# Kernel optimization log

Measured on AMD Instinct MI355X. Metric: run time of the kernel, lower is better.

The kernel has to match this reference:

```python
"""Hybrid decoder layer stack: Hymba-style parallel head groups mixing RWKV-7 time mixing
and chunked gated DeltaNet, with 16 prepended learned meta tokens.

Inputs:
  x            (BATCH, SEQ, D_MODEL)  residual-stream input
  meta_tokens  (N_META, D_MODEL)      learned meta tokens prepended at positions 0..15
  per-layer parameters stacked on a leading DEPTH axis
Output:
  (BATCH, SEQ, D_MODEL) final-RMSNormed hidden states of the real tokens (meta tokens dropped)

Each layer: h <- h + W_out [ RWKV7(group A) * silu(gate_A) ; GatedDeltaNet(group B) * silu(gate_B) ],
where all group inputs come from ONE combined input projection of RMSNorm(h).
"""
import math
import jax
import jax.numpy as jnp
from jax import lax

D_MODEL = 2048
BATCH = 4
SEQ = 4096
DEPTH = 1

N_META = 16
MIX_WIDTH = D_MODEL
RW_WIDTH = MIX_WIDTH // 2
RW_HEAD = 64
RW_HEADS = RW_WIDTH // RW_HEAD
RW_LORA_W = 64
RW_LORA_A = 64
RW_GN_EPS = 64e-5
RW_SHIFT_COLS = 3 * RW_WIDTH + RW_LORA_W + RW_LORA_A
DN_WIDTH = MIX_WIDTH - RW_WIDTH
DN_HEAD = 128
DN_HEADS = DN_WIDTH // DN_HEAD
CONV_W = 4
CHUNK = 64
NORM_EPS = 1e-6
IN_COLS = RW_SHIFT_COLS + RW_WIDTH + 3 * DN_WIDTH + 2 * DN_HEADS + DN_WIDTH


def rms_norm(x, w, eps=NORM_EPS):
    xf = x.astype(jnp.float32)
    y = xf * lax.rsqrt(jnp.mean(xf * xf, axis=-1, keepdims=True) + eps)
    return (y * w.astype(jnp.float32)).astype(x.dtype)


def l2_normalize(x, eps=1e-6):
    return x * lax.rsqrt(jnp.sum(x * x, axis=-1, keepdims=True) + eps)


def token_shift(p, mu):
    prev = jnp.pad(p, ((0, 0), (1, 0), (0, 0)))[:, :-1]
    return p + (prev - p) * mu


def rwkv7_mix(p_shift, gate, w0, w2, a0, a2, k_k, k_a, r_k, gn_w, gn_b):
    """RWKV-7 time mixing. p_shift: (B,L,RW_SHIFT_COLS) token-shifted, gate: (B,L,RW_WIDTH)."""
    B, L, _ = p_shift.shape
    p_shift = p_shift.astype(jnp.float32)
    r, k, v, lw, la = jnp.split(
        p_shift, [RW_WIDTH, 2 * RW_WIDTH, 3 * RW_WIDTH, 3 * RW_WIDTH + RW_LORA_W], axis=-1)
    w_log = -jax.nn.softplus(-(w0 + jnp.tanh(lw) @ w2)) - 0.5
    decay = jnp.exp(-jnp.exp(w_log))
    a = jax.nn.sigmoid(a0 + la @ a2)
    hd = lambda t: t.reshape(B, L, RW_HEADS, RW_HEAD)
    kk = l2_normalize(hd(k * k_k))
    k = k * (1.0 + (a - 1.0) * k_a)
    rh, kh, vh, dh, ah = hd(r), hd(k), hd(v), hd(decay), hd(a)
    tm = lambda t: jnp.moveaxis(t, 1, 0)
    xs = (tm(rh), tm(dh), tm(kh), tm(vh), tm(kk), tm(kk * ah))

    def step(S, inp):
        r_t, w_t, k_t, v_t, kk_t, b_t = inp
        sa = jnp.einsum('bhvk,bhk->bhv', S, kk_t)
        S = (S * w_t[:, :, None, :] - sa[..., None] * b_t[:, :, None, :]
             + v_t[..., None] * k_t[:, :, None, :])
        y = jnp.einsum('bhvk,bhk->bhv', S, r_t)
        return S, y

    S0 = jnp.zeros((B, RW_HEADS, RW_HEAD, RW_HEAD), jnp.float32)
    _, y = lax.scan(step, S0, xs)
    y = jnp.moveaxis(y, 0, 1)
    mean = jnp.mean(y, axis=-1, keepdims=True)
    var = jnp.mean(jnp.square(y - mean), axis=-1, keepdims=True)
    y = ((y - mean) * lax.rsqrt(var + RW_GN_EPS)).reshape(B, L, RW_WIDTH) * gn_w + gn_b
    bonus = jnp.sum(rh * kh * hd(jnp.broadcast_to(r_k, r.shape)), axis=-1, keepdims=True) * vh
    y = y + bonus.reshape(B, L, RW_WIDTH)
    return y * jax.nn.silu(gate.astype(jnp.float32))


def causal_dwconv(u, w):
    C = u.shape[-1]
    return lax.conv_general_dilated(
        u, w[:, None, :], window_strides=(1,), padding=[(CONV_W - 1, 0)],
        dimension_numbers=('NWC', 'WIO', 'NWC'), feature_group_count=C)


def gated_delta_mix(qkv, b, alpha, z, conv_w, A_log, dt_bias, norm_w):
    """Chunked gated delta rule. qkv: (B,L,3*DN_WIDTH), b/alpha: (B,L,DN_HEADS), z: (B,L,DN_WIDTH)."""
    B, L, _ = qkv.shape
    f32 = jnp.float32
    qkv = jax.nn.silu(causal_dwconv(qkv.astype(f32), conv_w.astype(f32)))
    q, k, v = jnp.split(qkv, [DN_WIDTH, 2 * DN_WIDTH], axis=-1)
    hd = lambda t: t.reshape(B, L, DN_HEADS, DN_HEAD)
    q = l2_normalize(hd(q)) * (DN_HEAD ** -0.5)
    k = l2_normalize(hd(k))
    v = hd(v)
    beta = jax.nn.sigmoid(b.astype(f32))
    g = -jnp.exp(A_log) * jax.nn.softplus(alpha.astype(f32) + dt_bias)

    pad_f = (-N_META) % CHUNK
    pad_b = (-(L + pad_f)) % CHUNK
    Lp = L + pad_f + pad_b
    Nc = Lp // CHUNK
    pad4 = ((0, 0), (pad_f, pad_b), (0, 0), (0, 0))
    pad3 = ((0, 0), (pad_f, pad_b), (0, 0))
    ch4 = lambda t: jnp.transpose(jnp.pad(t, pad4), (0, 2, 1, 3)).reshape(B, DN_HEADS, Nc, CHUNK, DN_HEAD)
    ch3 = lambda t: jnp.transpose(jnp.pad(t, pad3), (0, 2, 1)).reshape(B, DN_HEADS, Nc, CHUNK)
    q, k, v = ch4(q), ch4(k), ch4(v)
    beta, g = ch3(beta), ch3(g)

    g = jnp.cumsum(g, axis=-1)
    k_beta = k * beta[..., None]
    v_beta = v * beta[..., None]
    tri_incl = jnp.tril(jnp.ones((CHUNK, CHUNK), bool))
    tri_strict = jnp.tril(jnp.ones((CHUNK, CHUNK), bool), -1)
    decay_mask = jnp.exp(jnp.where(tri_incl, g[..., :, None] - g[..., None, :], -jnp.inf))
    M = jnp.where(tri_strict, jnp.einsum('bhncd,bhnsd->bhncs', k_beta, k) * decay_mask, 0.0)
    eye = jnp.eye(CHUNK, dtype=f32)
    T = lax.linalg.triangular_solve(M + eye, jnp.broadcast_to(eye, M.shape),
                                    left_side=True, lower=True, unit_diagonal=True)
    u = jnp.einsum('bhncs,bhnsd->bhncd', T, v_beta)
    w = jnp.einsum('bhncs,bhnsd->bhncd', T, k_beta * jnp.exp(g)[..., None])
    attn = jnp.where(tri_incl, jnp.einsum('bhncd,bhnsd->bhncs', q, k) * decay_mask, 0.0)

    def chunk_step(S, inp):
        q_c, k_c, u_c, w_c, g_c, a_c = inp
        v_new = u_c - jnp.einsum('bhck,bhkv->bhcv', w_c, S)
        o = (jnp.einsum('bhck,bhkv->bhcv', q_c * jnp.exp(g_c)[..., None], S)
             + jnp.einsum('bhcs,bhsv->bhcv', a_c, v_new))
        g_last = g_c[..., -1]
        S = (S * jnp.exp(g_last)[..., None, None]
             + jnp.einsum('bhck,bhcv->bhkv', k_c * jnp.exp(g_last[..., None] - g_c)[..., None], v_new))
        return S, o

    cm = lambda t: jnp.moveaxis(t, 2, 0)
    S0 = jnp.zeros((B, DN_HEADS, DN_HEAD, DN_HEAD), f32)
    _, o = lax.scan(chunk_step, S0, (cm(q), cm(k), cm(u), cm(w), cm(g), cm(attn)))
    o = jnp.moveaxis(o, 0, 2).reshape(B, DN_HEADS, Lp, DN_HEAD)
    o = jnp.transpose(o, (0, 2, 1, 3))[:, pad_f:pad_f + L]
    o = o * lax.rsqrt(jnp.mean(o * o, axis=-1, keepdims=True) + NORM_EPS) * norm_w
    o = o * jax.nn.silu(hd(z.astype(f32)))
    return o.reshape(B, L, DN_WIDTH)


def hybrid_layer(h, norm_w, w_in, shift_mu, rw_w0, rw_w2, rw_a0, rw_a2, rw_k_k, rw_k_a,
                 rw_r_k, rw_gn_w, rw_gn_b, dn_conv_w, dn_A_log, dn_dt_bias, dn_norm_w, w_out):
    u = rms_norm(h, norm_w)
    p = u @ w_in
    s1 = RW_SHIFT_COLS
    s2 = s1 + RW_WIDTH
    s3 = s2 + 3 * DN_WIDTH
    s4 = s3 + DN_HEADS
    s5 = s4 + DN_HEADS
    rw_p, rw_gate, dn_qkv, dn_b, dn_a, dn_z = jnp.split(p, [s1, s2, s3, s4, s5], axis=-1)
    y_a = rwkv7_mix(token_shift(rw_p.astype(jnp.float32), shift_mu), rw_gate, rw_w0, rw_w2,
                    rw_a0, rw_a2, rw_k_k, rw_k_a, rw_r_k, rw_gn_w, rw_gn_b)
    y_b = gated_delta_mix(dn_qkv, dn_b, dn_a, dn_z, dn_conv_w, dn_A_log, dn_dt_bias, dn_norm_w)
    y = jnp.concatenate([y_a, y_b], axis=-1).astype(h.dtype)
    return h + y @ w_out


def setup_inputs(seed: int = 0) -> dict:
    key = jax.random.key(seed)
    ks = jax.random.split(key, 20)
    f32 = jnp.float32
    nrm = lambda k, shape, s: s * jax.random.normal(k, shape, f32)
    x = nrm(ks[0], (BATCH, SEQ, D_MODEL), 1.0)
    meta_tokens = nrm(ks[1], (N_META, D_MODEL), 1.0)
    norm_w = 1.0 + nrm(ks[2], (DEPTH, D_MODEL), 0.02)
    w_in = nrm(ks[3], (DEPTH, D_MODEL, IN_COLS), D_MODEL ** -0.5)
    rw_shift_mu = jax.random.uniform(ks[4], (DEPTH, RW_SHIFT_COLS), f32)
    rw_w0 = jax.random.uniform(ks[5], (DEPTH, RW_WIDTH), f32, -6.0, 1.0)
    rw_w2 = nrm(ks[6], (DEPTH, RW_LORA_W, RW_WIDTH), 0.3 * RW_LORA_W ** -0.5)
    rw_a0 = nrm(ks[7], (DEPTH, RW_WIDTH), 0.1)
    rw_a2 = nrm(ks[8], (DEPTH, RW_LORA_A, RW_WIDTH), 0.3 * RW_LORA_A ** -0.5)
    rw_k_k = 0.85 + nrm(ks[9], (DEPTH, RW_WIDTH), 0.05)
    rw_k_a = 1.0 + nrm(ks[10], (DEPTH, RW_WIDTH), 0.05)
    rw_r_k = nrm(ks[11], (DEPTH, RW_WIDTH), 0.1)
    rw_gn_w = 1.0 + nrm(ks[12], (DEPTH, RW_WIDTH), 0.02)
    rw_gn_b = nrm(ks[13], (DEPTH, RW_WIDTH), 0.02)
    dn_conv_w = nrm(ks[14], (DEPTH, CONV_W, 3 * DN_WIDTH), CONV_W ** -0.5)
    dn_A_log = jnp.log(jax.random.uniform(ks[15], (DEPTH, DN_HEADS), f32, 1.0, 16.0))
    dt = jnp.exp(jax.random.uniform(ks[16], (DEPTH, DN_HEADS), f32, math.log(1e-3), math.log(1e-1)))
    dn_dt_bias = dt + jnp.log(-jnp.expm1(-dt))
    dn_norm_w = 1.0 + nrm(ks[17], (DEPTH, DN_HEAD), 0.02)
    w_out = nrm(ks[18], (DEPTH, MIX_WIDTH, D_MODEL), MIX_WIDTH ** -0.5)
    final_norm_w = 1.0 + nrm(ks[19], (D_MODEL,), 0.02)
    return {"x": x, "meta_tokens": meta_tokens, "norm_w": norm_w, "w_in": w_in,
            "rw_shift_mu": rw_shift_mu, "rw_w0": rw_w0, "rw_w2": rw_w2, "rw_a0": rw_a0,
            "rw_a2": rw_a2, "rw_k_k": rw_k_k, "rw_k_a": rw_k_a, "rw_r_k": rw_r_k,
            "rw_gn_w": rw_gn_w, "rw_gn_b": rw_gn_b, "dn_conv_w": dn_conv_w,
            "dn_A_log": dn_A_log, "dn_dt_bias": dn_dt_bias, "dn_norm_w": dn_norm_w,
            "w_out": w_out, "final_norm_w": final_norm_w}


def reference(x, meta_tokens, norm_w, w_in, rw_shift_mu, rw_w0, rw_w2, rw_a0, rw_a2,
              rw_k_k, rw_k_a, rw_r_k, rw_gn_w, rw_gn_b, dn_conv_w, dn_A_log, dn_dt_bias,
              dn_norm_w, w_out, final_norm_w):
    B = x.shape[0]
    meta = jnp.broadcast_to(meta_tokens.astype(x.dtype)[None], (B, N_META, x.shape[-1]))
    h = jnp.concatenate([meta, x], axis=1)
    for l in range(DEPTH):
        h = hybrid_layer(h, norm_w[l], w_in[l], rw_shift_mu[l], rw_w0[l], rw_w2[l], rw_a0[l],
                         rw_a2[l], rw_k_k[l], rw_k_a[l], rw_r_k[l], rw_gn_w[l], rw_gn_b[l],
                         dn_conv_w[l], dn_A_log[l], dn_dt_bias[l], dn_norm_w[l], w_out[l])
    h = rms_norm(h, final_norm_w)
    return h[:, N_META:]
```

## Files before the change

kernel.hip:

```cpp
#include <hip/hip_runtime.h>
#include <hip/hip_cooperative_groups.h>
#include <cstdio>
#include <cstdint>
namespace cg = cooperative_groups;
#ifndef TESTMODE
#define TESTMODE 0
#endif

#define LAS __attribute__((address_space(3)))
typedef unsigned short bf16_t;
typedef short bf16x8 __attribute__((ext_vector_type(8)));
typedef float f32x4 __attribute__((ext_vector_type(4)));
typedef unsigned u32x2 __attribute__((ext_vector_type(2)));
typedef unsigned u32x4 __attribute__((ext_vector_type(4)));

constexpr int NB = 4, SEQ = 4096, NMETA = 16, LT = SEQ + NMETA, DM = 2048;
constexpr int NREAL = NB * SEQ;
constexpr int TOK = NB * LT;
constexpr int MP = 16640;
constexpr int NP = 8448;
constexpr int C_R = 0, C_K = 1024, C_V = 2048, C_G = 3072, C_Z = 4096, C_DQ = 5120, C_DK = 6144, C_DV = 7168;
constexpr int C_LW = 8192, C_LA = 8256, C_DB = 8320, C_DA = 8328;
constexpr int NCH = 65;
constexpr int LDS_BYTES = 147456;

constexpr size_t MiB = 1u << 20;
constexpr size_t WS_ROWSS = 500 * MiB;
constexpr size_t WS_BAR = 512 * 1024;
constexpr size_t WS_CNT = 512 * 1024 + 16384;
constexpr size_t WS_DNG = 256 * 1024;
constexpr size_t WS_WOUTT = 1 * MiB;
constexpr size_t WS_W2T = 9 * MiB;
constexpr size_t WS_A2T = 9 * MiB + 256 * 1024;
constexpr size_t WS_P = 10 * MiB;
constexpr size_t WS_U = 279 * MiB;
constexpr size_t WS_WINT = 344 * MiB;
constexpr size_t WS_DNP = 279 * MiB;
constexpr size_t WS_RWP = 426 * MiB;
constexpr size_t DNP_BLK = 73728;
constexpr size_t WS_END = 502 * MiB;

struct Params {
    const float* x; const float* meta; const float* norm_w; const float* w_in; const float* mu; const float* w0; const float* w2;
    const float* a0; const float* a2; const float* k_k; const float* k_a; const float* r_k; const float* gn_w; const float* gn_b;
    const float* conv_w; const float* A_log; const float* dt_bias; const float* dn_norm_w; const float* w_out; const float* fnorm_w;
    float* out; unsigned char* ws;
};

typedef float f32x2_t __attribute__((ext_vector_type(2)));
typedef __bf16 bf16x2_t __attribute__((ext_vector_type(2)));
__device__ __forceinline__ unsigned cvt_pk_bf16(float lo, float hi) { const f32x2_t v = {lo, hi}; return __builtin_bit_cast(unsigned, __builtin_convertvector(v, bf16x2_t)); }
__device__ __forceinline__ unsigned cvt_pk_bf16_asm(float lo, float hi) { unsigned r; asm volatile("v_cvt_pk_bf16_f32 %0, %1, %2" : "=v"(r) : "v"(lo), "v"(hi)); return r; }
__device__ __forceinline__ int opaque_tid() { int t = threadIdx.x; asm volatile("" : "+v"(t)); return t; }
__device__ __forceinline__ float bf_lo(unsigned w) { return __uint_as_float(w << 16); }
__device__ __forceinline__ float bf_hi(unsigned w) { return __uint_as_float(w & 0xffff0000u); }
__device__ __forceinline__ float bf2f(bf16_t b) { return __uint_as_float(((unsigned)b) << 16); }
__device__ __forceinline__ int rowof(int b, int tp) { return tp < NMETA ? NREAL + b * NMETA + tp : b * SEQ + tp - NMETA; }
__device__ __forceinline__ float sigmoidf_(float x) { return __builtin_amdgcn_rcpf(1.f + __expf(-x)); }
__device__ __forceinline__ float siluf_(float x) { return x * __builtin_amdgcn_rcpf(1.f + __expf(-x)); }
__device__ __forceinline__ float softplusf_(float x) { return fmaxf(x, 0.f) + log1pf(__expf(-fabsf(x))); }
__device__ __forceinline__ float dppf(float x, const int ctrl_sel) {
    int v = __float_as_int(x), r;
    if (ctrl_sel == 0) r = __builtin_amdgcn_update_dpp(0, v, 0xB1, 0xF, 0xF, false);
    else if (ctrl_sel == 1) r = __builtin_amdgcn_update_dpp(0, v, 0x4E, 0xF, 0xF, false);
    else if (ctrl_sel == 2) r = __builtin_amdgcn_update_dpp(0, v, 0x141, 0xF, 0xF, false);
    else r = __builtin_amdgcn_update_dpp(0, v, 0x140, 0xF, 0xF, false);
    return __int_as_float(r);
}
__device__ __forceinline__ float sum8(float x) { x += dppf(x, 0); x += dppf(x, 1); x += dppf(x, 2); return x; }
__device__ __forceinline__ float sum16(float x) { x = sum8(x); x += dppf(x, 3); return x; }
__device__ __forceinline__ bf16x8 ldfrag(const unsigned char* base, int ld_elems, int r0, int k0, int lane) {
    const int lo = ((lane & 15) * ld_elems + (lane >> 4) * 8) * 2;
    return *(const bf16x8*)(base + lo + (r0 * ld_elems + k0) * 2);
}
#define MFMA16(a, b, c) __builtin_amdgcn_mfma_f32_16x16x32_bf16((a), (b), (c), 0, 0, 0)

namespace pg8 {
#define PG8_LAS __attribute__((address_space(3)))
constexpr int BM = 256, BK = 64, HALF = 128, HTB = HALF * BK * 2, STAGE_BYTES = 8 * HTB, NXCD = 8, WGM = 8;
__host__ __device__ __forceinline__ int lds_byte(int r, int c) { const int st = (r >> 4) * 2 + (c >> 5), rr = r & 15, cc = c & 31, ob = rr * 64 + cc * 2; return st * 1024 + (ob ^ (((ob >> 9) & 1) << 5)); }
__host__ __device__ __forceinline__ void stage_rc(int b, int& R, int& C) { const int st = b / 1024, sb = b % 1024, swz = sb ^ (((sb >> 9) & 1) << 5); R = (st >> 1) * 16 + swz / 64; C = (st & 1) * 32 + (swz % 64) / 2; }
__host__ __device__ __forceinline__ int perm32(int rho) { const int n = rho >> 4, i = rho & 15; return 8 * (i >> 2) + 4 * n + (i & 3); }
struct Unit { int pm, pn; };
struct Gemm { const bf16_t* A; const bf16_t* Bt; int M, N, K, lda; };
struct StaticOrder {
    int nM, nN, nwg, G, c;
    __host__ __device__ void init(int M, int N, int G_, int c_) { nM = M / BM; nN = N / BM; nwg = nM * nN; G = G_; c = c_; }
    __host__ __device__ bool next(int i, Unit& u) const {
        const long L = (long)i * G + c; if (L >= nwg) return false;
        int wgid = (int)L; { const int q = nwg / NXCD, r = nwg % NXCD, xcd = wgid % NXCD, off = wgid / NXCD; wgid = (xcd < r ? xcd * (q + 1) : r * (q + 1) + (xcd - r) * q) + off; }
        const int nig = WGM * nN, gid = wgid / nig, fm = gid * WGM, gsz = (nM - fm) < WGM ? (nM - fm) : WGM;
        u.pm = fm + ((wgid % nig) % gsz); u.pn = (wgid % nig) / gsz; return true;
    }
    __device__ __forceinline__ void a_ready(const Unit&) const {}
    __device__ __forceinline__ void done(const Unit&) const {}
};
struct EpiBf16 {
    static constexpr bool PERM = true;
    bf16_t* O; int ldc;
    __device__ __forceinline__ void operator()(const f32x4 (&acc)[2][2][4][2], const Unit& u, int wr, int wc, int fr, int fq) const {
        const int row0 = u.pm * BM + wr * 64 + fr; const int col0 = u.pn * BM + wc * 32 + 8 * fq;
#pragma unroll
        for (int ai = 0; ai < 2; ++ai)
#pragma unroll
            for (int m = 0; m < 4; ++m) { bf16_t* rowp = O + (size_t)(row0 + ai * HALF + m * 16) * ldc + col0;
#pragma unroll
                for (int bj = 0; bj < 2; ++bj) { const f32x4 v0 = acc[ai][bj][m][0], v1 = acc[ai][bj][m][1];
                    u32x4 w; w.x = cvt_pk_bf16_asm(v0[0], v0[1]); w.y = cvt_pk_bf16_asm(v0[2], v0[3]); w.z = cvt_pk_bf16_asm(v1[0], v1[1]); w.w = cvt_pk_bf16_asm(v1[2], v1[3]);
                    *(u32x4*)(rowp + bj * HALF) = w; } }
    }
};
struct EpiResid {
    static constexpr bool PERM = false;
    const float* base; float* out; int ldc; float* rowss;
    __device__ __forceinline__ void operator()(const f32x4 (&acc)[2][2][4][2], const Unit& u, int wr, int wc, int fr, int fq) const {
        const int row0 = u.pm * BM + wr * 64 + fr, col0 = u.pn * BM + wc * 32 + 4 * fq;
#pragma unroll
        for (int ai = 0; ai < 2; ++ai)
#pragma unroll
            for (int m = 0; m < 4; ++m) { const int row = row0 + ai * HALF + m * 16; const size_t off = (size_t)row * ldc + col0; float ss = 0.f;
#pragma unroll
                for (int bj = 0; bj < 2; ++bj)
#pragma unroll
                    for (int n = 0; n < 2; ++n) { const f32x4 bs = *(const f32x4*)(base + off + bj * HALF + n * 16); const f32x4 v = bs + acc[ai][bj][m][n];
                        *(f32x4*)(out + off + bj * HALF + n * 16) = v; ss += v[0] * v[0] + v[1] * v[1] + v[2] * v[2] + v[3] * v[3]; }
                ss += __shfl_xor(ss, 16); ss += __shfl_xor(ss, 32);
                if (fq == 0) rowss[(size_t)row * 32 + u.pn * 4 + wc] = ss; }
    }
};

struct EpiResidNorm {
    static constexpr bool PERM = false;
    const float* base; float* out; int ldc; float* rowss; unsigned* cnt; const float* fw;
    __device__ __forceinline__ void operator()(f32x4 (&acc)[2][2][4][2], const Unit& u, int wr, int wc, int fr, int fq) const {
        const int row0 = u.pm * BM + wr * 64 + fr, col0 = u.pn * BM + wc * 32 + 4 * fq;
#pragma unroll
        for (int ai = 0; ai < 2; ++ai)
#pragma unroll
            for (int m = 0; m < 4; ++m) { const int row = row0 + ai * HALF + m * 16; const size_t off = (size_t)row * ldc + col0; float ss = 0.f;
#pragma unroll
                for (int bj = 0; bj < 2; ++bj)
#pragma unroll
                    for (int n = 0; n < 2; ++n) { const f32x4 bs = *(const f32x4*)(base + off + bj * HALF + n * 16); const f32x4 v = bs + acc[ai][bj][m][n];
                        acc[ai][bj][m][n] = v; ss += v[0] * v[0] + v[1] * v[1] + v[2] * v[2] + v[3] * v[3]; }
                ss += __shfl_xor(ss, 16); ss += __shfl_xor(ss, 32);
                if (fq == 0) __hip_atomic_store(rowss + (size_t)row * 32 + u.pn * 4 + wc, ss, __ATOMIC_RELAXED, __HIP_MEMORY_SCOPE_AGENT); }
        asm volatile("s_waitcnt vmcnt(0)" ::: "memory");
        unsigned* c = cnt + (u.pm * 2 + wr) * 64;
        if ((threadIdx.x & 63) == 0) (void)__hip_atomic_fetch_add(c, 1u, __ATOMIC_RELAXED, __HIP_MEMORY_SCOPE_AGENT);
        {   unsigned spins = 0;
            while ((unsigned)__builtin_amdgcn_readfirstlane((int)__hip_atomic_load(c, __ATOMIC_RELAXED, __HIP_MEMORY_SCOPE_AGENT)) < 32u) { __builtin_amdgcn_s_sleep(2); if (++spins > (1u << 22)) break; } }
        __builtin_amdgcn_fence(__ATOMIC_ACQUIRE, "agent");
        asm volatile("s_waitcnt vmcnt(0)" ::: "memory");
        f32x4 fwv[2][2];
#pragma unroll
        for (int bj = 0; bj < 2; ++bj)
#pragma unroll
            for (int n = 0; n < 2; ++n) fwv[bj][n] = *(const f32x4*)(fw + col0 + bj * HALF + n * 16);
#pragma unroll
        for (int ai = 0; ai < 2; ++ai)
#pragma unroll
            for (int m = 0; m < 4; ++m) { const int row = row0 + ai * HALF + m * 16; const size_t off = (size_t)row * ldc + col0;
                const f32x4 p0 = *(const f32x4*)(rowss + (size_t)row * 32 + fq * 8), p1 = *(const f32x4*)(rowss + (size_t)row * 32 + fq * 8 + 4);
                float t = ((p0[0] + p0[1]) + (p0[2] + p0[3])) + ((p1[0] + p1[1]) + (p1[2] + p1[3]));
                t += __shfl_xor(t, 16); t += __shfl_xor(t, 32);
                const float sc = rsqrtf(t * (1.f / 2048.f) + 1e-6f);
#pragma unroll
                for (int bj = 0; bj < 2; ++bj)
#pragma unroll
                    for (int n = 0; n < 2; ++n) { const f32x4 v = acc[ai][bj][m][n], w = fwv[bj][n];
                        *(f32x4*)(out + off + bj * HALF + n * 16) = (f32x4){v[0] * sc * w[0], v[1] * sc * w[1], v[2] * sc * w[2], v[3] * sc * w[3]}; } }
    }
};
struct PanelOrder {
    int c;
    __device__ bool next(int i, Unit& u) const { if (i >= 2) return false; const int x = c & 7, y = c >> 3; u.pm = 32 * i + 4 * x + (y >> 3); u.pn = y & 7; return true; }
    __device__ __forceinline__ void a_ready(const Unit&) const {}
    __device__ __forceinline__ void done(const Unit&) const {}
};

template <class Epi, class Sched, bool ALIGN_EPI = false, bool SP2 = false>
__device__ __forceinline__ void gemm_phase(PG8_LAS unsigned char* lds, const Gemm g, const Sched& S, const Epi& E) {
    const int tid = opaque_tid(), wid = __builtin_amdgcn_readfirstlane(tid >> 6), lane = tid & 63, wr = wid >> 2, wc = wid & 3, fr = lane & 15, fq = lane >> 4;
    const int K = g.K, nt = K / BK, lda = g.lda;
    unsigned voffA[2], voffB[2];
#pragma unroll
    for (int i = 0; i < 2; ++i) { int R, C; stage_rc(tid * 16 + i * 8192, R, C); const int Rb = Epi::PERM ? ((R & ~31) + perm32(R & 31)) : R;
        voffA[i] = (unsigned)(R * lda + C) * 2u; voffB[i] = (unsigned)(Rb * K + C) * 2u; }
    const size_t kstep = (size_t)(BK * 2);
    const size_t hstepA = (size_t)HALF * lda * 2, hstepB = (size_t)HALF * K * 2;
    const size_t tstepA = 2 * hstepA, tstepB = 2 * hstepB;
    const unsigned ldsw = (unsigned)wid * 1024u;
    const int aoff = lds_byte(wr * 64 + fr, fq * 8), boff = lds_byte(wc * 32 + fr, fq * 8);
#define PG8_SA(b, h) (((b) * 2 + (h)) * HTB)
#define PG8_SB(b, h) ((4 + (b) * 2 + (h)) * HTB)
#define PG8_STAGE(bufoff, gbase, voff) do { _Pragma("unroll") for (int _i = 0; _i < 2; ++_i) \
        __builtin_amdgcn_global_load_lds((const unsigned*)((const char*)(gbase) + (voff)[_i]), (PG8_LAS unsigned*)(lds + (bufoff) + ldsw + _i * 8192), 16, 0, 0); } while (0)
#define PG8_LDA(dst, b, h) do { _Pragma("unroll") for (int m = 0; m < 4; ++m) _Pragma("unroll") for (int k = 0; k < 2; ++k) dst[m][k] = *(const PG8_LAS bf16x8*)(lds + PG8_SA(b, h) + aoff + m * 2048 + k * 1024); } while (0)
#define PG8_LDB(dst, b, h) do { _Pragma("unroll") for (int n = 0; n < 2; ++n) _Pragma("unroll") for (int k = 0; k < 2; ++k) dst[n][k] = *(const PG8_LAS bf16x8*)(lds + PG8_SB(b, h) + boff + n * 2048 + k * 1024); } while (0)
#define PG8_MMA(ai, bj, At, Bt) do { __builtin_amdgcn_s_setprio(1); _Pragma("unroll") for (int m = 0; m < 4; ++m) _Pragma("unroll") for (int n = 0; n < 2; ++n) _Pragma("unroll") for (int k = 0; k < 2; ++k) \
        acc[ai][bj][m][n] = __builtin_amdgcn_mfma_f32_16x16x32_bf16(Bt[n][k], At[m][k], acc[ai][bj][m][n], 0, 0, 0); __builtin_amdgcn_s_setprio(0); } while (0)
#define PG8_WAIT_V(n) asm volatile("s_waitcnt vmcnt(" #n ")" ::: "memory")
#define PG8_WAIT_L(n) asm volatile("s_waitcnt lgkmcnt(" #n ")" ::: "memory")
#define PG8_BAR __builtin_amdgcn_s_barrier()
#define PG8_SCHED __builtin_amdgcn_sched_barrier(0)
    Unit cur, nxt; int ui = 0;
    if (!S.next(0, cur)) return;
    f32x4 acc[2][2][4][2];
#pragma unroll
    for (int a = 0; a < 2; ++a)
#pragma unroll
        for (int b = 0; b < 2; ++b)
#pragma unroll
            for (int m = 0; m < 4; ++m)
#pragma unroll
                for (int n = 0; n < 2; ++n) acc[a][b][m][n] = (f32x4){0.f, 0.f, 0.f, 0.f};
    bf16x8 At[4][2], B0[2][2], B1[2][2];
    const char* cA = (const char*)g.A + (size_t)cur.pm * tstepA; const char* cB = (const char*)g.Bt + (size_t)cur.pn * tstepB;
    S.a_ready(cur);
    if constexpr (SP2) {
        PG8_STAGE(PG8_SB(0, 0), cB, voffB); PG8_STAGE(PG8_SB(0, 1), cB + hstepB, voffB); PG8_STAGE(PG8_SA(0, 0), cA, voffA); PG8_STAGE(PG8_SA(0, 1), cA + hstepA, voffA);
        if (wr == 1) PG8_BAR;
        PG8_WAIT_V(2); PG8_BAR;
        PG8_STAGE(PG8_SB(1, 0), cB + kstep, voffB); PG8_STAGE(PG8_SA(1, 0), cA + kstep, voffA); PG8_STAGE(PG8_SB(1, 1), cB + hstepB + kstep, voffB);
        PG8_WAIT_V(6); PG8_BAR;
    } else {
    PG8_STAGE(PG8_SB(0, 0), cB, voffB); PG8_STAGE(PG8_SA(0, 0), cA, voffA); PG8_STAGE(PG8_SB(0, 1), cB + hstepB, voffB); PG8_STAGE(PG8_SA(0, 1), cA + hstepA, voffA);
    if (wr == 1) PG8_BAR;
    PG8_WAIT_V(4); PG8_BAR;
    PG8_STAGE(PG8_SB(1, 0), cB + kstep, voffB); PG8_STAGE(PG8_SA(1, 0), cA + kstep, voffA); PG8_STAGE(PG8_SB(1, 1), cB + hstepB + kstep, voffB);
    PG8_WAIT_V(6); PG8_BAR;
    }
    for (;;) {
        const bool has_next = S.next(ui + 1, nxt);
        const char* nA = has_next ? (const char*)g.A + (size_t)nxt.pm * tstepA : cA; const char* nB = has_next ? (const char*)g.Bt + (size_t)nxt.pn * tstepB : cB;
        for (int t = 0; t < nt; t += 2) {
            const bool last = (t == nt - 2);
            const char* a1 = cA + (size_t)(t + 1) * kstep;
            const char* a2 = last ? nA : cA + (size_t)(t + 2) * kstep; const char* b2 = last ? nB : cB + (size_t)(t + 2) * kstep;
            const char* a3 = a2 + kstep; const char* b3 = b2 + kstep;
            if (last && has_next) S.a_ready(nxt);
            if constexpr (SP2) {
            PG8_LDB(B0, 0, 0); PG8_LDB(B1, 0, 1); PG8_SCHED; PG8_LDA(At, 0, 0); PG8_STAGE(PG8_SA(1, 1), a1 + hstepA, voffA);
            PG8_WAIT_V(8); PG8_WAIT_L(0); PG8_BAR; PG8_MMA(0, 0, At, B0); PG8_MMA(0, 1, At, B1); PG8_BAR; PG8_SCHED;
            PG8_LDA(At, 0, 1); PG8_STAGE(PG8_SB(0, 0), b2, voffB); PG8_STAGE(PG8_SB(0, 1), b2 + hstepB, voffB); PG8_STAGE(PG8_SA(0, 0), a2, voffA);
            PG8_WAIT_V(8); PG8_WAIT_L(0); PG8_BAR; PG8_MMA(1, 0, At, B0); PG8_MMA(1, 1, At, B1); PG8_BAR; PG8_SCHED;
            PG8_LDB(B0, 1, 0); PG8_LDB(B1, 1, 1); PG8_SCHED; PG8_LDA(At, 1, 0); PG8_STAGE(PG8_SA(0, 1), a2 + hstepA, voffA);
            PG8_WAIT_V(8); PG8_WAIT_L(0); PG8_BAR; PG8_MMA(0, 0, At, B0); PG8_MMA(0, 1, At, B1); PG8_BAR; PG8_SCHED;
            PG8_LDA(At, 1, 1); PG8_STAGE(PG8_SB(1, 0), b3, voffB); PG8_STAGE(PG8_SB(1, 1), b3 + hstepB, voffB); PG8_STAGE(PG8_SA(1, 0), a3, voffA);
            PG8_WAIT_V(8); PG8_WAIT_L(0); PG8_BAR; PG8_MMA(1, 0, At, B0); PG8_MMA(1, 1, At, B1); PG8_BAR; PG8_SCHED;
            } else {
            PG8_LDB(B0, 0, 0); PG8_SCHED; PG8_LDA(At, 0, 0); PG8_STAGE(PG8_SA(1, 1), a1 + hstepA, voffA);
            PG8_WAIT_L(8); PG8_BAR; PG8_WAIT_L(0); PG8_MMA(0, 0, At, B0); PG8_BAR; PG8_SCHED;
            PG8_LDB(B1, 0, 1); PG8_STAGE(PG8_SB(0, 0), b2, voffB);
            PG8_BAR; PG8_WAIT_L(0); PG8_MMA(0, 1, At, B1); PG8_BAR;
            PG8_LDA(At, 0, 1); PG8_STAGE(PG8_SA(0, 0), a2, voffA);
            PG8_BAR; PG8_WAIT_L(0); PG8_MMA(1, 0, At, B0); PG8_BAR; PG8_SCHED;
            PG8_STAGE(PG8_SB(0, 1), b2 + hstepB, voffB);
            PG8_WAIT_V(6); PG8_BAR; PG8_MMA(1, 1, At, B1); PG8_BAR;
            PG8_LDB(B0, 1, 0); PG8_SCHED; PG8_LDA(At, 1, 0); PG8_STAGE(PG8_SA(0, 1), a2 + hstepA, voffA);
            PG8_WAIT_L(8); PG8_BAR; PG8_WAIT_L(0); PG8_MMA(0, 0, At, B0); PG8_BAR; PG8_SCHED;
            PG8_LDB(B1, 1, 1); PG8_STAGE(PG8_SB(1, 0), b3, voffB);
            PG8_BAR; PG8_WAIT_L(0); PG8_MMA(0, 1, At, B1); PG8_BAR;
            PG8_LDA(At, 1, 1); PG8_STAGE(PG8_SA(1, 0), a3, voffA);
            PG8_BAR; PG8_WAIT_L(0); PG8_MMA(1, 0, At, B0); PG8_BAR; PG8_SCHED;
            PG8_STAGE(PG8_SB(1, 1), b3 + hstepB, voffB);
            PG8_WAIT_V(6); PG8_BAR; PG8_MMA(1, 1, At, B1); PG8_BAR;
            }
        }
        if constexpr (ALIGN_EPI) { if (wr == 0) PG8_BAR; }
        E(acc, cur, wr, wc, fr, fq); S.done(cur);
        if (!has_next) break;
#pragma unroll
        for (int a = 0; a < 2; ++a)
#pragma unroll
            for (int b = 0; b < 2; ++b)
#pragma unroll
                for (int m = 0; m < 4; ++m)
#pragma unroll
                    for (int n = 0; n < 2; ++n) acc[a][b][m][n] = (f32x4){0.f, 0.f, 0.f, 0.f};
        cur = nxt; cA = nA; cB = nB; ++ui;
        if constexpr (ALIGN_EPI) { if (wr == 1) PG8_BAR; }
    }
    PG8_WAIT_V(0);
    if constexpr (!ALIGN_EPI) { if (wr == 0) PG8_BAR; }
    PG8_BAR;
#undef PG8_SA
#undef PG8_SB
#undef PG8_STAGE
#undef PG8_LDA
#undef PG8_LDB
#undef PG8_MMA
#undef PG8_WAIT_V
#undef PG8_WAIT_L
#undef PG8_BAR
#undef PG8_SCHED
}
}

__device__ __forceinline__ int refcol_win(int j) {
    if (j < 3072) return j;
    if (j < 4096) return 3200 + (j - 3072);
    if (j < 5120) return 7312 + (j - 4096);
    if (j < 8192) return 4224 + (j - 5120);
    if (j < 8320) return 3072 + (j - 8192);
    if (j < 8336) return 7296 + (j - 8320);
    return -1;
}
struct TJob { const float* src; bf16_t* dst; int src_ld, dst_ld, j0, k0, K; bool winmap; };
__device__ __forceinline__ TJob p0_decode(const Params& p, int job) {
    constexpr int J_WIN = (NP / 64) * 16, J_WOUT = (DM / 64) * 16, J_L = 16;
    TJob t;
    if (job < J_WIN) { t.src = p.w_in; t.src_ld = 8336; t.dst = (bf16_t*)(p.ws + WS_WINT); t.dst_ld = DM; t.j0 = (job >> 4) * 64; t.k0 = (job & 15) * 128; t.K = DM; t.winmap = true; }
    else if (job < J_WIN + J_WOUT) { const int q = job - J_WIN; t.src = p.w_out; t.src_ld = DM; t.dst = (bf16_t*)(p.ws + WS_WOUTT); t.dst_ld = DM; t.j0 = (q >> 4) * 64; t.k0 = (q & 15) * 128; t.K = DM; t.winmap = false; }
    else if (job < J_WIN + J_WOUT + J_L) { const int q = job - J_WIN - J_WOUT; t.src = p.w2; t.src_ld = 1024; t.dst = (bf16_t*)(p.ws + WS_W2T); t.dst_ld = 64; t.j0 = q * 64; t.k0 = 0; t.K = 64; t.winmap = false; }
    else { const int q = job - J_WIN - J_WOUT - J_L; t.src = p.a2; t.src_ld = 1024; t.dst = (bf16_t*)(p.ws + WS_A2T); t.dst_ld = 64; t.j0 = q * 64; t.k0 = 0; t.K = 64; t.winmap = false; }
    return t;
}
__device__ __forceinline__ void p0_load(const TJob& t, int tid, float (&v)[16]) {
    const int jj = tid & 63, j = t.j0 + jj; const int rc = t.winmap ? refcol_win(j) : j;
#pragma unroll
    for (int i = 0; i < 16; ++i) { const int k = t.k0 + i * 8 + (tid >> 6); v[i] = (rc >= 0 && k < t.K) ? t.src[(size_t)k * t.src_ld + rc] : 0.f; }
}
__device__ __forceinline__ void phase0(const Params& p, unsigned char* lds) {
    float* tile = (float*)lds;
    const int tid = opaque_tid(), G = gridDim.x, bid = blockIdx.x;
    constexpr int NJ = (NP / 64) * 16 + (DM / 64) * 16 + 32;
    {
        float v[16]; int job = bid;
// ... 691 lines not shown
        bf16x8 gbd[2][2], gkd[2][2];
#pragma unroll
        for (int q = 0; q < 2; ++q) { const int kt = half * 2 + q;
            gbd[q][0] = ldfrag(sBd, 72, kt * 16, 0, lane); gbd[q][1] = ldfrag(sBd, 72, kt * 16, 32, lane);
            gkd[q][0] = ldfrag(sKd, 72, kt * 16, 0, lane); gkd[q][1] = ldfrag(sKd, 72, kt * 16, 32, lane); }
        const f32x4 zero4 = {0.f, 0.f, 0.f, 0.f};
#pragma unroll
        for (int q = 0; q < 2; ++q) { const int tt = half * 2 + q;
            const bf16x8 ab0 = ldfrag(sAb, 72, tt * 16, 0, lane), ab1 = ldfrag(sAb, 72, tt * 16, 32, lane), ak0 = ldfrag(sAk, 72, tt * 16, 0, lane), ak1 = ldfrag(sAk, 72, tt * 16, 32, lane);
            f32x4 aq = MFMA16(gp1a, ab0, zero4), a1 = MFMA16(ak0, gva, zero4), a2 = MFMA16(ab0, gp2a, zero4);
            aq = MFMA16(gp1b, ab1, aq); a1 = MFMA16(ak1, gvb, a1); a2 = MFMA16(ab1, gp2b, a2);
            const int t = tt * 16 + l15, k0 = c * 16 + quad * 4;
            const u32x2 rw = *(const u32x2*)(sRho + (t * 72 + k0) * 2);
            f32x4 ovq = {bf_lo(rw.x) - aq[0], bf_hi(rw.x) - aq[1], bf_lo(rw.y) - aq[2], bf_hi(rw.y) - aq[3]};
            *(u32x2*)(gQ + t * 64 + k0) = PACK4(ovq);
            f32x4 ovy = a1 - a2;
            *(u32x2*)(gY0 + ((tt * 4 + c) * 64 + lane) * 4) = PACK4(ovy); }
#pragma unroll
        for (int q = 0; q < 2; ++q) { const int kt = half * 2 + q;
            f32x4 af = MFMA16(gp1a, gbd[q][0], zero4), a1 = MFMA16(gkd[q][0], gva, zero4), a2 = MFMA16(gbd[q][0], gp2a, zero4);
            af = MFMA16(gp1b, gbd[q][1], af); a1 = MFMA16(gkd[q][1], gvb, a1); a2 = MFMA16(gbd[q][1], gp2b, a2);
            f32x4 ovf = {-af[0], -af[1], -af[2], -af[3]};
            *(u32x2*)(gF + (kt * 16 + l15) * 64 + c * 16 + quad * 4) = PACK4(ovf);
            f32x4 ovs = a1 - a2;
            *(u32x2*)(gS0 + ((kt * 4 + c) * 64 + lane) * 4) = PACK4(ovs); }
    }
    __syncthreads();
}

struct RwSet { u32x4 pq, pf; u32x2 py[4], ps[4]; float wc1; u32x4 cv, qv, gt; float bsc; };
__device__ __forceinline__ void rw_fetch(const Params& p, RwSet& s, int bh, int n, int b, int chn, int tid, int wave, int lane, int quad) {
    const bf16_t* P = (const bf16_t*)(p.ws + WS_P);
    const unsigned char* blk = rwp_ptr(p, bh * NCH + n);
    const int w4 = wave & 3;
    s.pq = *(const u32x4*)(blk + tid * 16); s.pf = *(const u32x4*)(blk + 8192 + tid * 16);
#pragma unroll
    for (int i = 0; i < 4; ++i) { s.py[i] = *(const u32x2*)(blk + 16384 + (((i * 4 + w4) * 64 + lane) * 8)); s.ps[i] = *(const u32x2*)(blk + 24576 + (((i * 4 + w4) * 64 + lane) * 8)); }
    s.wc1 = ((const float*)(blk + 32768))[tid & 63];
    const int tp = n * 64 + (tid >> 3) - 48, tpc = tp < 0 ? 0 : tp, tpp = tp < 1 ? 0 : tp - 1;
    const bf16_t* rowp = P + (size_t)rowof(b, tpc) * NP + chn;
    s.cv = *(const u32x4*)(rowp + C_V); s.gt = *(const u32x4*)(rowp + C_G); s.bsc = ((const float*)(blk + 33024))[tid >> 3];
    s.qv = *(const u32x4*)(P + (size_t)rowof(b, tpp) * NP + chn + C_V);
    if (tp < 1) s.qv = (u32x4){0u, 0u, 0u, 0u};
}
__device__ __forceinline__ void rw_chunk(const Params& p, RwSet& s, f32x4 (&S)[4], int bh, int n, int b, int chn, int tid, int wave, int lane, int l15, int quad,
                                         unsigned char* Ql, unsigned char* Fl, unsigned char* St, float* Yl, const float* Cst) {
    bf16_t* P = (bf16_t*)(p.ws + WS_P);
    const int pt = tid >> 3, pc8 = (tid & 7) * 8;
    __syncthreads();
    *(u32x4*)(Ql + ((tid >> 3) * 72 + (tid & 7) * 8) * 2) = s.pq; *(u32x4*)(Fl + ((tid >> 3) * 72 + (tid & 7) * 8) * 2) = s.pf;
    f32x4 y[4], sadd[4];
#pragma unroll
    for (int i = 0; i < 4; ++i) { y[i] = (f32x4){bf_lo(s.py[i].x), bf_hi(s.py[i].x), bf_lo(s.py[i].y), bf_hi(s.py[i].y)};
        sadd[i] = (f32x4){bf_lo(s.ps[i].x), bf_hi(s.ps[i].x), bf_lo(s.ps[i].y), bf_hi(s.ps[i].y)}; }
    float* WCl = Yl + 64 * 68 + 192;
    if (tid < 64) WCl[tid] = s.wc1;
    const u32x4 cv = s.cv, qv = s.qv, gt = s.gt; const float bsc = s.bsc;
    const int tp = n * 64 + pt - 48; const bool valid = tp >= 0;
    __syncthreads();
    if (n + 2 < NCH) rw_fetch(p, s, bh, n + 2, b, chn, tid, wave, lane, quad);
    if (wave < 4) {
#pragma unroll
        for (int kt = 0; kt < 4; ++kt) *(u32x2*)(St + (l15 * 72 + kt * 16 + quad * 4) * 2) = PACK4(S[kt]);
        asm volatile("s_waitcnt lgkmcnt(0)" ::: "memory");
        const bf16x8 sf0 = ldfrag(St, 72, 0, 0, lane), sf1 = ldfrag(St, 72, 0, 32, lane);
        bf16x8 fq[4][2], ff[4][2];
#pragma unroll
        for (int i = 0; i < 4; ++i) { ff[i][0] = ldfrag(Fl, 72, i * 16, 0, lane); ff[i][1] = ldfrag(Fl, 72, i * 16, 32, lane); }
#pragma unroll
        for (int i = 0; i < 4; ++i) { fq[i][0] = ldfrag(Ql, 72, i * 16, 0, lane); fq[i][1] = ldfrag(Ql, 72, i * 16, 32, lane); }
        f32x4 sn[4];
#pragma unroll
        for (int kt = 0; kt < 4; ++kt) sn[kt] = S[kt] * *(const f32x4*)(WCl + kt * 16 + quad * 4) + sadd[kt];
#pragma unroll
        for (int kt = 0; kt < 4; ++kt) sn[kt] = MFMA16(ff[kt][0], sf0, sn[kt]);
#pragma unroll
        for (int kt = 0; kt < 4; ++kt) S[kt] = MFMA16(ff[kt][1], sf1, sn[kt]);
#pragma unroll
        for (int ct = 0; ct < 4; ++ct) y[ct] = MFMA16(fq[ct][0], sf0, y[ct]);
#pragma unroll
        for (int ct = 0; ct < 4; ++ct) y[ct] = MFMA16(fq[ct][1], sf1, y[ct]);
#pragma unroll
        for (int ct = 0; ct < 4; ++ct)
#pragma unroll
            for (int j = 0; j < 4; ++j) Yl[(ct * 16 + quad * 4 + j) * 68 + wave * 16 + l15] = y[ct][j];
    }
    __syncthreads();
    {
        const f32x4 y0 = *(const f32x4*)(Yl + pt * 68 + pc8), y1 = *(const f32x4*)(Yl + pt * 68 + pc8 + 4);
        float yv[8] = {y0[0], y0[1], y0[2], y0[3], y1[0], y1[1], y1[2], y1[3]};
        float sm = 0.f;
#pragma unroll
        for (int e = 0; e < 8; ++e) sm += yv[e];
        sm = sum8(sm); const float mean = sm * (1.f / 64.f);
        float sq = 0.f;
#pragma unroll
        for (int e = 0; e < 8; ++e) { yv[e] -= mean; sq += yv[e] * yv[e]; }
        sq = sum8(sq); const float rstd = rsqrtf(sq * (1.f / 64.f) + 64e-5f);
        float ov[8], muv[8], gw[8], gb[8];
#pragma unroll
        for (int e = 0; e < 8; ++e) { muv[e] = Cst[pc8 + e]; gw[e] = Cst[64 + pc8 + e]; gb[e] = Cst[128 + pc8 + e]; }
#pragma unroll
        for (int e = 0; e < 4; ++e) {
            const float c0 = bf_lo(cv[e]), c1 = bf_hi(cv[e]);
            const float v0 = c0 + (bf_lo(qv[e]) - c0) * muv[2 * e], v1 = c1 + (bf_hi(qv[e]) - c1) * muv[2 * e + 1];
            ov[2 * e] = (yv[2 * e] * rstd * gw[2 * e] + gb[2 * e] + bsc * v0) * siluf_(bf_lo(gt[e]));
            ov[2 * e + 1] = (yv[2 * e + 1] * rstd * gw[2 * e + 1] + gb[2 * e + 1] + bsc * v1) * siluf_(bf_hi(gt[e])); }
        if (valid) { u32x4 w; w.x = cvt_pk_bf16(ov[0], ov[1]); w.y = cvt_pk_bf16(ov[2], ov[3]); w.z = cvt_pk_bf16(ov[4], ov[5]); w.w = cvt_pk_bf16(ov[6], ov[7]);
            *(u32x4*)(P + (size_t)rowof(b, tp) * NP + chn + C_G) = w; }
    }
}
__device__ __forceinline__ void rw_scan(const Params& p, int bh, unsigned char* lds) {
    const int b = bh >> 4, h = bh & 15, tid = opaque_tid(), lane = tid & 63, wave = tid >> 6, l15 = lane & 15, quad = lane >> 4;
    unsigned char* Ql = lds; unsigned char* Fl = lds + 9216;
    unsigned char* St = lds + 18432 + (wave & 3) * 2304;
    float* Yl = (float*)(lds + 27648);
    f32x4 S[4];
#pragma unroll
    for (int i = 0; i < 4; ++i) S[i] = (f32x4){0.f, 0.f, 0.f, 0.f};
    const int chn = h * 64 + (tid & 7) * 8;
    float* Cst = (float*)(lds + 45056);
    if (tid < 64) { Cst[tid] = p.mu[C_V + h * 64 + tid]; Cst[64 + tid] = p.gn_w[h * 64 + tid]; Cst[128 + tid] = p.gn_b[h * 64 + tid]; }
    RwSet s0, s1;
#pragma unroll
    for (int i = 0; i < 4; ++i) { s0.py[i] = (u32x2){0u, 0u}; s0.ps[i] = (u32x2){0u, 0u}; s1.py[i] = s0.py[i]; s1.ps[i] = s0.ps[i]; }
    rw_fetch(p, s0, bh, 0, b, chn, tid, wave, lane, quad);
    rw_fetch(p, s1, bh, 1, b, chn, tid, wave, lane, quad);
#pragma unroll 1
    for (int n = 0; n + 3 < NCH; n += 4) {
        rw_chunk(p, s0, S, bh, n, b, chn, tid, wave, lane, l15, quad, Ql, Fl, St, Yl, Cst);
        rw_chunk(p, s1, S, bh, n + 1, b, chn, tid, wave, lane, l15, quad, Ql, Fl, St, Yl, Cst);
        rw_chunk(p, s0, S, bh, n + 2, b, chn, tid, wave, lane, l15, quad, Ql, Fl, St, Yl, Cst);
        rw_chunk(p, s1, S, bh, n + 3, b, chn, tid, wave, lane, l15, quad, Ql, Fl, St, Yl, Cst);
    }
    static_assert(NCH % 4 == 1, "tail below handles exactly one chunk");
    rw_chunk(p, s0, S, bh, NCH - 1, b, chn, tid, wave, lane, l15, quad, Ql, Fl, St, Yl, Cst);
}
__global__ void __launch_bounds__(512, 2) hymba_fwd(Params p) {
    extern __shared__ __attribute__((aligned(16))) unsigned char lds[];
    cg::grid_group grid = cg::this_grid();
#define GSYNC() do { asm volatile("s_waitcnt vmcnt(0)" ::: "memory"); grid.sync(); \
        if (threadIdx.x < 64) { __builtin_amdgcn_fence(__ATOMIC_ACQUIRE, "agent"); asm volatile("s_waitcnt vmcnt(0)" ::: "memory"); } __syncthreads(); } while (0)
    const int G = gridDim.x, bid = blockIdx.x;
    volatile LAS unsigned* xbst = (volatile LAS unsigned*)((LAS unsigned char*)lds + (LDS_BYTES - 16));
    if (threadIdx.x == 0) { xbst[0] = 0u; xbst[1] = 0u; }
    __syncthreads();
    const XcdBarrier xbar = xcd_barrier_post((unsigned*)(p.ws + WS_BAR), xbst);
    bf16_t* P = (bf16_t*)(p.ws + WS_P);
    GSYNC();
    phase0(p, lds);
    xcd_barrier(xbar);
    {
        pg8::Gemm g{(const bf16_t*)(p.ws + WS_U), (const bf16_t*)(p.ws + WS_WINT), MP, NP, DM, DM};
        pg8::StaticOrder S; S.init(MP, NP, G, bid);
        pg8::EpiBf16 E{P, NP};
        pg8::gemm_phase<pg8::EpiBf16, pg8::StaticOrder, true, true>((PG8_LAS unsigned char*)lds, g, S, E);
    }
    xcd_barrier(xbar);
    {
        RwIn rin; int job = bid;
#pragma unroll
        for (int i = 0; i < 4; ++i) rin.mul[i] = *(const f32x4*)(p.mu + 3072 + (threadIdx.x & 7) * 16 + 4 * i);
        if (job < 64 * NCH) rw_load(p, job, rin, threadIdx.x);
        for (; job < 64 * NCH; job += G) rw_prep(p, job, lds, rin, job + G < 64 * NCH ? job + G : -1);
    }
    {
        DnIn din; int job = (bid + 192) % G;
        if (job < 32 * NCH) dn_load(p, job, din, threadIdx.x);
        for (; job < 32 * NCH; job += G) dn_prep(p, job, lds, din, job + G < 32 * NCH ? job + G : -1);
    }
    xcd_barrier(xbar);
    for (int job = bid; job < 64 + 32 * DN_PARTS; job += G) {
        if (job < 64) rw_scan(p, job, lds);
        else { const int q = job - 64, grp = q / (8 * DN_PARTS), r = q % (8 * DN_PARTS);
               dn_scan(p, grp * 8 + (r & 7), r >> 3, lds); }
        __syncthreads();
    }
    xcd_barrier(xbar);
    {
        const int tidp = opaque_tid(); DnPostIn pin, cur; int job = bid;
        if (job < 32 * NCH) dn_post_load(p, job, pin, tidp);
        for (; job < 32 * NCH; job += G) { cur = pin; if (job + G < 32 * NCH) dn_post_load(p, job + G, pin, tidp); dn_post(p, job, cur, tidp); }
    }
    xcd_barrier(xbar);
    if (G == 256) {
        pg8::Gemm g{P + C_G, (const bf16_t*)(p.ws + WS_WOUTT), NREAL, DM, DM, NP};
        pg8::PanelOrder S; S.c = bid;
        pg8::EpiResidNorm E{p.x, p.out, DM, (float*)(p.ws + WS_ROWSS), (unsigned*)(p.ws + WS_CNT), p.fnorm_w};
        pg8::gemm_phase<pg8::EpiResidNorm, pg8::PanelOrder, false, true>((PG8_LAS unsigned char*)lds, g, S, E);
    } else {
        {
            pg8::Gemm g{P + C_G, (const bf16_t*)(p.ws + WS_WOUTT), NREAL, DM, DM, NP};
            pg8::StaticOrder S; S.init(NREAL, DM, G, bid);
            pg8::EpiResid E{p.x, p.out, DM, (float*)(p.ws + WS_ROWSS)};
            pg8::gemm_phase<pg8::EpiResid, pg8::StaticOrder>((PG8_LAS unsigned char*)lds, g, S, E);
        }
        xcd_barrier(xbar);
        phase_final(p);
    }
}

extern "C" void kernel_launch(void* const* d_in, const int* in_sizes, int n_in, void* d_out, int out_size, void* d_ws, size_t ws_size, hipStream_t stream) {
    static int grid_blocks = 0;
    if (grid_blocks == 0) {
        if (n_in != 20 || ws_size < WS_END) { fprintf(stderr, "kernel_launch: unexpected n_in %d / ws_size %zu (need %zu)\n", n_in, ws_size, (size_t)WS_END); grid_blocks = -1; return; }
        int dev = 0, cus = 0, per_cu = 0;
        (void)hipGetDevice(&dev);
        (void)hipDeviceGetAttribute(&cus, hipDeviceAttributeMultiprocessorCount, dev);
        if (hipFuncSetAttribute((const void*)hymba_fwd, hipFuncAttributeMaxDynamicSharedMemorySize, LDS_BYTES) != hipSuccess) { fprintf(stderr, "kernel_launch: hipFuncSetAttribute failed\n"); grid_blocks = -1; return; }
        (void)hipOccupancyMaxActiveBlocksPerMultiprocessor(&per_cu, (const void*)hymba_fwd, 512, LDS_BYTES);
        (void)hipGetLastError();
        if (per_cu < 1) per_cu = 1;
        grid_blocks = cus * per_cu;
        if (grid_blocks > 256) grid_blocks = 256;
    }
    if (grid_blocks < 0) return;
    Params p{};
    p.x = (const float*)d_in[0]; p.meta = (const float*)d_in[1]; p.norm_w = (const float*)d_in[2]; p.w_in = (const float*)d_in[3]; p.mu = (const float*)d_in[4];
    p.w0 = (const float*)d_in[5]; p.w2 = (const float*)d_in[6]; p.a0 = (const float*)d_in[7]; p.a2 = (const float*)d_in[8]; p.k_k = (const float*)d_in[9];
    p.k_a = (const float*)d_in[10]; p.r_k = (const float*)d_in[11]; p.gn_w = (const float*)d_in[12]; p.gn_b = (const float*)d_in[13]; p.conv_w = (const float*)d_in[14];
    p.A_log = (const float*)d_in[15]; p.dt_bias = (const float*)d_in[16]; p.dn_norm_w = (const float*)d_in[17]; p.w_out = (const float*)d_in[18]; p.fnorm_w = (const float*)d_in[19];
    p.out = (float*)d_out; p.ws = (unsigned char*)d_ws;
    (void)hipMemsetAsync((unsigned char*)d_ws + WS_BAR, 0, 16384 + 128 * 256, stream);
    void* args[] = {&p};
    hipError_t e = hipLaunchCooperativeKernel((const void*)hymba_fwd, dim3(grid_blocks), dim3(512), args, LDS_BYTES, stream);
    if (e != hipSuccess) fprintf(stderr, "cooperative launch failed: %s (grid %d)\n", hipGetErrorString(e), grid_blocks);
}
```

Baseline: 1.304 ms.

## Custom GEMM tile order with leftover tiles overlapped into RWKV prep phase

When the grid has 256 blocks, the input-projection GEMM uses a hand-built tile schedule. It defers 97 tiles, which appear to be the tiles the RWKV prep does not read, so the main pass fills a whole number of waves. After the barrier, 97 blocks compute those leftover tiles while the other blocks start RWKV prep jobs, and the RWKV prep work is repartitioned unevenly between the two block groups. The aim is to remove the tail imbalance of the GEMM wave and overlap it with the next phase. The risk is that the hardcoded tile mapping is wrong, or that the downstream DeltaNet phase reads the leftover tiles before they are written.

```diff
diff --git a/kernel.hip b/kernel.hip
--- a/kernel.hip
+++ b/kernel.hip
@@ -175,6 +175,35 @@
 struct PanelOrder {
     int c;
     __device__ bool next(int i, Unit& u) const { if (i >= 2) return false; const int x = c & 7, y = c >> 3; u.pm = 32 * i + 4 * x + (y >> 3); u.pn = y & 7; return true; }
+    __device__ __forceinline__ void a_ready(const Unit&) const {}
+    __device__ __forceinline__ void done(const Unit&) const {}
+};
+
+struct MainOrder2048 {
+    int G, c;
+    __device__ bool next(int i, Unit& u) const {
+        const int L = i * G + c; if (L >= 2048) return false;
+        const int w = (L & 7) * 256 + (L >> 3);
+        if (w < 200) { const int cc = w >> 3; u.pm = w & 7; u.pn = cc < 12 ? cc : cc + 8; }
+        else if (w < 431) { const int x = w - 200;
+            if (x < 96) { u.pn = x >> 3; u.pm = 8 + (x & 7); }
+            else if (x < 99) { u.pn = 12; u.pm = 13 + (x - 96); }
+            else if (x < 127) { const int y = x - 99; u.pn = 13 + (y >> 2); u.pm = 12 + (y & 3); }
+            else { const int y = x - 127; u.pn = 20 + (y >> 3); u.pm = 8 + (y & 7); } }
+        else if (w < 2015) { const int x = w - 431, g = 2 + x / 264, y = x % 264; u.pn = y >> 3; u.pm = g * 8 + (y & 7); }
+        else { u.pm = 64; u.pn = w - 2015; }
+        return true;
+    }
+    __device__ __forceinline__ void a_ready(const Unit&) const {}
+    __device__ __forceinline__ void done(const Unit&) const {}
+};
+struct LeftOrder97 {
+    int c;
+    __device__ bool next(int i, Unit& u) const {
+        if (i > 0 || c >= 97) return false;
+        if (c < 96) { u.pm = c >> 3; u.pn = 12 + (c & 7); } else { u.pm = 12; u.pn = 12; }
+        return true;
+    }
     __device__ __forceinline__ void a_ready(const Unit&) const {}
     __device__ __forceinline__ void done(const Unit&) const {}
 };
@@ -1172,17 +1201,25 @@
     xcd_barrier(xbar);
     {
         pg8::Gemm g{(const bf16_t*)(p.ws + WS_U), (const bf16_t*)(p.ws + WS_WINT), MP, NP, DM, DM};
-        pg8::StaticOrder S; S.init(MP, NP, G, bid);
         pg8::EpiBf16 E{P, NP};
-        pg8::gemm_phase<pg8::EpiBf16, pg8::StaticOrder, true, true>((PG8_LAS unsigned char*)lds, g, S, E);
+        if (G == 256) { pg8::MainOrder2048 S; S.G = G; S.c = bid; pg8::gemm_phase<pg8::EpiBf16, pg8::MainOrder2048, true, true>((PG8_LAS unsigned char*)lds, g, S, E); }
+        else { pg8::StaticOrder S; S.init(MP, NP, G, bid); pg8::gemm_phase<pg8::EpiBf16, pg8::StaticOrder, true, true>((PG8_LAS unsigned char*)lds, g, S, E); }
     }
     xcd_barrier(xbar);
-    {
-        RwIn rin; int job = bid;
+    if (G == 256 && bid < 97) {
+        pg8::Gemm g{(const bf16_t*)(p.ws + WS_U), (const bf16_t*)(p.ws + WS_WINT), MP, NP, DM, DM};
+        pg8::EpiBf16 E{P, NP};
+        pg8::LeftOrder97 S; S.c = bid;
+        pg8::gemm_phase<pg8::EpiBf16, pg8::LeftOrder97, true, true>((PG8_LAS unsigned char*)lds, g, S, E);
+    }
+    {
+        RwIn rin; int job = bid, stride = G, end = 64 * NCH;
+        if (G == 256) { constexpr int NA = 97, JA = 14;
+            if (bid < NA) { job = bid; stride = NA; end = NA * JA; } else { job = NA * JA + (bid - NA); stride = G - NA; } }
 #pragma unroll
         for (int i = 0; i < 4; ++i) rin.mul[i] = *(const f32x4*)(p.mu + 3072 + (threadIdx.x & 7) * 16 + 4 * i);
-        if (job < 64 * NCH) rw_load(p, job, rin, threadIdx.x);
-        for (; job < 64 * NCH; job += G) rw_prep(p, job, lds, rin, job + G < 64 * NCH ? job + G : -1);
+        if (job < end) rw_load(p, job, rin, threadIdx.x);
+        for (; job < end; job += stride) rw_prep(p, job, lds, rin, job + stride < end ? job + stride : -1);
     }
     {
         DnIn din; int job = (bid + 192) % G;
```

After: 1.285 ms. About the same (-1.4%).
